# Kernel optimization log

Hardware: AMD Instinct MI355X
Metric: run time of the kernel (lower is better)

## Reference

```python
"""Two-layer hybrid residual trunk for a streaming encoder (chunk-causal, CHUNK = 64).

Layer 0 (even): one combined input projection whose columns are split between a
short gated convolution mixer (LFM2 / Hymba style) and forgetting attention
(FoX, per-head data-dependent cumulative log-forget bias, QK-norm, causal,
swept in 128-query blocks). The two outputs are concatenated and sent through
one output projection.
Layer 1 (odd): Griffin / Hawk recurrent block (gelu gate branch times a
width-4 causal conv followed by RG-LRU, computed with an associative scan).
Every layer is followed by a PEER product-key expert-retrieval channel mixer
and a Gemma-3n style gated per-layer input embedding.

Inputs:  x (BATCH, SEQ, D_MODEL) float32, p (DEPTH, BATCH, SEQ, 256) float32,
         plus per-layer parameters stacked on a leading layer axis.
Output:  (BATCH, SEQ, D_MODEL) residual stream after DEPTH layers.
"""
import jax, jax.numpy as jnp
from jax import lax

D_MODEL = 1024
BATCH = 2
SEQ = 16384
DEPTH = 2

N_EVEN = (DEPTH + 1) // 2
N_ODD = DEPTH // 2
EPS = 1e-6

CONV_CH = D_MODEL // 2
CONV_W = 3
FOX_HEADS = 8
FOX_HEAD_DIM = 64
FOX_DIM = FOX_HEADS * FOX_HEAD_DIM
Q_BLOCK = 128
EVEN_IN = 3 * CONV_CH + 3 * FOX_DIM + FOX_HEADS
EVEN_SPLITS = (CONV_CH, 2 * CONV_CH, 3 * CONV_CH, 3 * CONV_CH + FOX_DIM,
               3 * CONV_CH + 2 * FOX_DIM, 3 * CONV_CH + 3 * FOX_DIM)

LRU_WIDTH = D_MODEL
LRU_HEADS = 8
LRU_BLOCK = LRU_WIDTH // LRU_HEADS
LRU_CONV_W = 4
LRU_C = 8.0

PEER_HEADS = 8
N_KEYS = 128
N_EXPERTS = N_KEYS * N_KEYS
PEER_TOPK = 16
QUERY_DIM = 256
HALF = QUERY_DIM // 2
TOKEN_BLOCK = 128

PLE_DIM = 256


def rms_norm(x, g):
    xf = x.astype(jnp.float32)
    y = xf * lax.rsqrt(jnp.mean(xf * xf, axis=-1, keepdims=True) + EPS)
    return (y * g.astype(jnp.float32)).astype(x.dtype)


def causal_conv(x, w):
    width = w.shape[0]
    s = x.shape[1]
    xp = jnp.pad(x, ((0, 0), (width - 1, 0), (0, 0)))
    y = xp[:, 0:s, :] * w[0]
    for k in range(1, width):
        y = y + xp[:, k:k + s, :] * w[k]
    return y


def forgetting_attention(q, k, v, log_f):
    b, s, h, dh = q.shape
    scale = dh ** -0.5
    fh = jnp.cumsum(log_f, axis=1).transpose(0, 2, 1)
    qh = q.transpose(0, 2, 1, 3)
    kh = k.transpose(0, 2, 1, 3)
    vh = v.transpose(0, 2, 1, 3)
    n_blk = s // Q_BLOCK

    def q_block(qi):
        start = qi * Q_BLOCK
        qb = lax.dynamic_slice_in_dim(qh, start, Q_BLOCK, axis=2).astype(jnp.float32)
        fq = lax.dynamic_slice_in_dim(fh, start, Q_BLOCK, axis=2)
        tq = start + jnp.arange(Q_BLOCK)

        def kv_step(kj, carry):
            m, l, acc = carry
            ks = kj * Q_BLOCK
            kb = lax.dynamic_slice_in_dim(kh, ks, Q_BLOCK, axis=2).astype(jnp.float32)
            vb = lax.dynamic_slice_in_dim(vh, ks, Q_BLOCK, axis=2).astype(jnp.float32)
            fk = lax.dynamic_slice_in_dim(fh, ks, Q_BLOCK, axis=2)
            tk = ks + jnp.arange(Q_BLOCK)
            sc = (jnp.einsum('bhqd,bhkd->bhqk', qb, kb) * scale
                  + fq[..., :, None] - fk[..., None, :])
            sc = jnp.where(tk[None, :] <= tq[:, None], sc, -jnp.inf)
            m_new = jnp.maximum(m, jnp.max(sc, axis=-1))
            pr = jnp.exp(sc - m_new[..., None])
            corr = jnp.exp(m - m_new)
            l = l * corr + jnp.sum(pr, axis=-1)
            acc = acc * corr[..., None] + jnp.einsum('bhqk,bhkd->bhqd', pr, vb)
            return m_new, l, acc

        init = (jnp.full((b, h, Q_BLOCK), -jnp.inf, jnp.float32),
                jnp.zeros((b, h, Q_BLOCK), jnp.float32),
                jnp.zeros((b, h, Q_BLOCK, dh), jnp.float32))
        _, l, acc = lax.fori_loop(0, qi + 1, kv_step, init)
        return acc / l[..., None]

    out = lax.map(q_block, jnp.arange(n_blk))
    out = out.transpose(1, 0, 3, 2, 4).reshape(b, s, h * dh)
    return out.astype(q.dtype)


def mix_even(hn, w_in, b_forget, conv_w, q_gain, k_gain, w_out):
    b, s, _ = hn.shape
    z = hn @ w_in
    gb, gc, xa, q, k, v, f = jnp.split(z, EVEN_SPLITS, axis=-1)
    ya = gb * causal_conv(gc * xa, conv_w)
    q = rms_norm(q.reshape(b, s, FOX_HEADS, FOX_HEAD_DIM), q_gain)
    k = rms_norm(k.reshape(b, s, FOX_HEADS, FOX_HEAD_DIM), k_gain)
    v = v.reshape(b, s, FOX_HEADS, FOX_HEAD_DIM)
    log_f = jax.nn.log_sigmoid(f.astype(jnp.float32) + b_forget.astype(jnp.float32))
    yb = forgetting_attention(q, k, v, log_f)
    return jnp.concatenate([ya, yb], axis=-1) @ w_out


def _lin_combine(c1, c2):
    a1, b1 = c1
    a2, b2 = c2
    return a1 * a2, a2 * b1 + b2


def mix_odd(hn, w_in, conv_w, conv_b, w_a, b_a, w_x, b_x, lru_param, w_out):
    b, s, _ = hn.shape
    gate, xr = jnp.split(hn @ w_in, 2, axis=-1)
    xr = causal_conv(xr, conv_w) + conv_b
    xb = xr.reshape(b, s, LRU_HEADS, LRU_BLOCK)
    r = jax.nn.sigmoid(jnp.einsum('bshi,hij->bshj', xb, w_a).reshape(b, s, LRU_WIDTH)
                       .astype(jnp.float32) + b_a.astype(jnp.float32))
    i = jax.nn.sigmoid(jnp.einsum('bshi,hij->bshj', xb, w_x).reshape(b, s, LRU_WIDTH)
                       .astype(jnp.float32) + b_x.astype(jnp.float32))
    log_a = -LRU_C * r * jax.nn.softplus(-lru_param.astype(jnp.float32))
    a = jnp.exp(log_a)
    mult = jnp.sqrt(-jnp.expm1(2.0 * log_a))
    u = mult * (i * xr.astype(jnp.float32))
    _, hs = lax.associative_scan(_lin_combine, (a, u), axis=1)
    y = hs.astype(hn.dtype) * jax.nn.gelu(gate)
    return y @ w_out


def peer(hn, w_query, sub_keys, expert_u, expert_v):
    b, s, d = hn.shape
    tokens = hn.reshape(-1, TOKEN_BLOCK, d)

    def block(xt):
        t = xt.shape[0]
        q = (xt @ w_query).reshape(t, PEER_HEADS, 2, HALF)
        sc = jnp.einsum('thcd,ckd->thck', q, sub_keys).astype(jnp.float32)
        top_s, top_i = lax.top_k(sc, PEER_TOPK)
        cand = top_s[:, :, 0, :, None] + top_s[:, :, 1, None, :]
        best_s, best_c = lax.top_k(cand.reshape(t, PEER_HEADS, PEER_TOPK * PEER_TOPK), PEER_TOPK)
        i1 = jnp.take_along_axis(top_i[:, :, 0], best_c // PEER_TOPK, axis=-1)
        i2 = jnp.take_along_axis(top_i[:, :, 1], best_c % PEER_TOPK, axis=-1)
        idx = (i1 * N_KEYS + i2).reshape(t, PEER_HEADS * PEER_TOPK)
        g = jax.nn.softmax(best_s, axis=-1).reshape(t, PEER_HEADS * PEER_TOPK)
        u = expert_u[idx]
        v = expert_v[idx]
        act = jax.nn.gelu(jnp.einsum('td,tnd->tn', xt, u).astype(jnp.float32))
        return jnp.einsum('tn,tnd->td', (g * act).astype(xt.dtype), v)

    out = lax.map(block, tokens)
    return out.reshape(b, s, d)


def setup_inputs(seed: int = 0) -> dict:
    key = jax.random.key(seed)
    ks = jax.random.split(key, 32)

    def nrm(k, shape, fan_in):
        return jax.random.normal(k, shape, jnp.float32) * (fan_in ** -0.5)

    def gain(k, shape):
        return 1.0 + 0.05 * jax.random.normal(k, shape, jnp.float32)

    def small(k, shape):
        return 0.1 * jax.random.normal(k, shape, jnp.float32)

    rad = jax.random.uniform(ks[19], (N_ODD, LRU_WIDTH), jnp.float32, minval=0.9, maxval=0.999)
    base = rad ** (1.0 / LRU_C)
    lru_param = jnp.log(base) - jnp.log1p(-base)

    return {
        "x": jax.random.normal(ks[0], (BATCH, SEQ, D_MODEL), jnp.float32),
        "p": jax.random.normal(ks[1], (DEPTH, BATCH, SEQ, PLE_DIM), jnp.float32),
        "norm_mix": gain(ks[2], (DEPTH, D_MODEL)),
        "norm_ffn": gain(ks[3], (DEPTH, D_MODEL)),
        "norm_ple": gain(ks[4], (DEPTH, D_MODEL)),
        "even_w_in": nrm(ks[5], (N_EVEN, D_MODEL, EVEN_IN), D_MODEL),
        "even_b_forget": jax.random.uniform(ks[6], (N_EVEN, FOX_HEADS), jnp.float32, minval=1.0, maxval=6.0),
        "even_conv_w": nrm(ks[7], (N_EVEN, CONV_W, CONV_CH), CONV_W),
        "even_q_gain": gain(ks[8], (N_EVEN, FOX_HEAD_DIM)),
        "even_k_gain": gain(ks[9], (N_EVEN, FOX_HEAD_DIM)),
        "even_w_out": nrm(ks[10], (N_EVEN, CONV_CH + FOX_DIM, D_MODEL), CONV_CH + FOX_DIM),
        "odd_w_in": nrm(ks[11], (N_ODD, D_MODEL, 2 * LRU_WIDTH), D_MODEL),
        "odd_conv_w": nrm(ks[12], (N_ODD, LRU_CONV_W, LRU_WIDTH), LRU_CONV_W),
        "odd_conv_b": small(ks[13], (N_ODD, LRU_WIDTH)),
        "odd_w_a": nrm(ks[14], (N_ODD, LRU_HEADS, LRU_BLOCK, LRU_BLOCK), LRU_BLOCK),
        "odd_b_a": small(ks[15], (N_ODD, LRU_WIDTH)),
        "odd_w_x": nrm(ks[16], (N_ODD, LRU_HEADS, LRU_BLOCK, LRU_BLOCK), LRU_BLOCK),
        "odd_b_x": small(ks[17], (N_ODD, LRU_WIDTH)),
        "odd_lru_param": lru_param,
        "odd_w_out": nrm(ks[18], (N_ODD, LRU_WIDTH, D_MODEL), LRU_WIDTH),
        "peer_w_query": nrm(ks[20], (DEPTH, D_MODEL, PEER_HEADS * QUERY_DIM), D_MODEL),
        "peer_sub_keys": nrm(ks[21], (DEPTH, 2, N_KEYS, HALF), HALF),
        "peer_u": nrm(ks[22], (DEPTH, N_EXPERTS, D_MODEL), D_MODEL),
        "peer_v": nrm(ks[23], (DEPTH, N_EXPERTS, D_MODEL), D_MODEL),
        "ple_w_up": nrm(ks[24], (DEPTH, PLE_DIM, D_MODEL), PLE_DIM),
        "ple_w_gate": nrm(ks[25], (DEPTH, D_MODEL, D_MODEL), D_MODEL),
    }


def reference(x, p, norm_mix, norm_ffn, norm_ple, even_w_in, even_b_forget, even_conv_w,
              even_q_gain, even_k_gain, even_w_out, odd_w_in, odd_conv_w, odd_conv_b,
              odd_w_a, odd_b_a, odd_w_x, odd_b_x, odd_lru_param, odd_w_out,
              peer_w_query, peer_sub_keys, peer_u, peer_v, ple_w_up, ple_w_gate):
    h = x
    for layer in range(DEPTH):
        j = layer // 2
        hn = rms_norm(h, norm_mix[layer])
        if layer % 2 == 0:
            h = h + mix_even(hn, even_w_in[j], even_b_forget[j], even_conv_w[j],
                             even_q_gain[j], even_k_gain[j], even_w_out[j])
        else:
            h = h + mix_odd(hn, odd_w_in[j], odd_conv_w[j], odd_conv_b[j], odd_w_a[j],
                            odd_b_a[j], odd_w_x[j], odd_b_x[j], odd_lru_param[j], odd_w_out[j])
        h = h + peer(rms_norm(h, norm_ffn[layer]), peer_w_query[layer], peer_sub_keys[layer],
                     peer_u[layer], peer_v[layer])
        gate = jax.nn.sigmoid(rms_norm(h, norm_ple[layer]) @ ple_w_gate[layer])
        h = h + (p[layer] @ ple_w_up[layer]) * gate
    return h
```

## Files before the change

kernel.hip:

```cpp
#include <hip/hip_runtime.h>
#include <hip/hip_cooperative_groups.h>
#include <stdint.h>
#include <cstdio>
namespace cg = cooperative_groups;

typedef unsigned short bf16_t;
typedef short bf16x8 __attribute__((ext_vector_type(8)));
typedef float f32x16 __attribute__((ext_vector_type(16)));
typedef float f32x4 __attribute__((ext_vector_type(4)));
typedef unsigned u32x4 __attribute__((ext_vector_type(4)));
typedef unsigned u32x2 __attribute__((ext_vector_type(2)));
typedef float f32x2_t __attribute__((ext_vector_type(2)));
typedef __bf16 bf16x2_t __attribute__((ext_vector_type(2)));
#define DEV __device__ __forceinline__

constexpr int T_TOK = 32768, SEQ = 16384, DM = 1024, NPANEL = 256;
constexpr float EPS = 1e-6f, LOG2E = 1.4426950408889634f;
constexpr size_t MB = 1u << 20;
constexpr size_t WS_FLOC = 0;
constexpr size_t WS_PTOT = 1 * MB;
constexpr size_t WS_APROD = 2 * MB;
constexpr size_t WS_HEND = 3 * MB;
constexpr size_t WS_W = 4 * MB;
constexpr size_t W_IN0 = WS_W, W_OUT0 = WS_W + 6 * MB, W_IN1 = WS_W + 8 * MB, W_AX = WS_W + 12 * MB, W_OUT1 = WS_W + 13 * MB,
                 W_QB = WS_W + 15 * MB, W_SK = WS_W + 23 * MB, W_PT = WS_W + 24 * MB, W_UP = WS_W + 32 * MB, W_GATE = WS_W + 33 * MB;
constexpr size_t WS_TAB = 44 * MB;
constexpr size_t WS_PB = 172 * MB;
constexpr size_t WS_HN = 204 * MB;
constexpr size_t WS_Z = 268 * MB;
constexpr size_t WS_VT = 460 * MB;
constexpr size_t WS_END = 492 * MB;
constexpr size_t SLICE = 768 * 1024;

constexpr int LDS_BYTES = 131072;
constexpr int LROW = 144;
constexpr int G_B = 128 * LROW, G_STAGE = 384 * LROW;
constexpr int LDS_MISC = 2 * G_STAGE;

extern __shared__ __attribute__((aligned(16))) unsigned char smem[];

struct Params {
  const float *x, *p, *norm_mix, *norm_ffn, *norm_ple, *even_w_in, *even_b_forget, *even_conv_w, *even_q_gain, *even_k_gain, *even_w_out,
      *odd_w_in, *odd_conv_w, *odd_conv_b, *odd_w_a, *odd_b_a, *odd_w_x, *odd_b_x, *odd_lru, *odd_w_out,
      *peer_wq, *peer_sk, *peer_u, *peer_v, *ple_up, *ple_gate;
  float* out; unsigned char* ws;
};

DEV unsigned pk2(float lo, float hi) { f32x2_t v = {lo, hi}; bf16x2_t b = __builtin_convertvector(v, bf16x2_t); return __builtin_bit_cast(unsigned, b); }
DEV float bflo(unsigned u) { return __uint_as_float(u << 16); }
DEV float bfhi(unsigned u) { return __uint_as_float(u & 0xffff0000u); }
DEV float bf2f(bf16_t v) { return __uint_as_float((unsigned)v << 16); }
DEV bf16_t f2bf(float f) { return (bf16_t)(pk2(f, 0.f) & 0xffffu); }
DEV int tid_l() { int t = threadIdx.x; asm volatile("" : "+v"(t)); return t; }
DEV float wave_sum(float v) {
#pragma unroll
  for (int o = 1; o < 64; o <<= 1) v += __shfl_xor(v, o);
  return v;
}
DEV float gelu_tanh(float x) { const float u = 1.5957691216057308f * (x + 0.044715f * x * x * x); return x / (1.f + __expf(-u)); }
DEV float sigmoidf_(float x) { return 1.f / (1.f + __expf(-x)); }

DEV void gemm_kloop(f32x16 (&acc)[2][2], const bf16_t* A, int lda, const bf16_t* Bt, int ldb, int K) {
  const int tid = tid_l(), lane = tid & 63, wid = tid >> 6, wm = wid & 1, wn = wid >> 1, l32 = lane & 31, hi = lane >> 5;
  const int c = tid & 7, r = tid >> 3;
  const bf16_t* ga = A + (size_t)r * lda + c * 8;
  const bf16_t* gb = Bt + (size_t)r * ldb + c * 8;
  const int sa = r * LROW + c * 16, sb = G_B + r * LROW + c * 16;
  const int xa = (64 * wm + l32) * LROW + hi * 16, wb = G_B + (64 * wn + l32) * LROW + hi * 16;
  u32x4 ra[2], rb[4];
  const int nk = K >> 6;
  __syncthreads();
#pragma unroll
  for (int i = 0; i < 2; ++i) ra[i] = *(const u32x4*)(ga + (size_t)i * 64 * lda);
#pragma unroll
  for (int i = 0; i < 4; ++i) rb[i] = *(const u32x4*)(gb + (size_t)i * 64 * ldb);
#pragma unroll
  for (int i = 0; i < 2; ++i) *(u32x4*)(smem + sa + i * 64 * LROW) = ra[i];
#pragma unroll
  for (int i = 0; i < 4; ++i) *(u32x4*)(smem + sb + i * 64 * LROW) = rb[i];
  __syncthreads();
#pragma nounroll
  for (int kt = 0; kt < nk; ++kt) {
    const int st = (kt & 1) * G_STAGE;
    const bool more = kt + 1 < nk;
    if (more) {
      ga += 64; gb += 64;
#pragma unroll
      for (int i = 0; i < 2; ++i) ra[i] = *(const u32x4*)(ga + (size_t)i * 64 * lda);
#pragma unroll
      for (int i = 0; i < 4; ++i) rb[i] = *(const u32x4*)(gb + (size_t)i * 64 * ldb);
    }
#pragma unroll
    for (int ks = 0; ks < 4; ++ks) {
      bf16x8 xf[2], wf[2];
#pragma unroll
      for (int mb = 0; mb < 2; ++mb) xf[mb] = *(const bf16x8*)(smem + st + xa + mb * 32 * LROW + ks * 32);
#pragma unroll
      for (int nb = 0; nb < 2; ++nb) wf[nb] = *(const bf16x8*)(smem + st + wb + nb * 32 * LROW + ks * 32);
#pragma unroll
      for (int nb = 0; nb < 2; ++nb)
#pragma unroll
        for (int mb = 0; mb < 2; ++mb) acc[nb][mb] = __builtin_amdgcn_mfma_f32_32x32x16_bf16(wf[nb], xf[mb], acc[nb][mb], 0, 0, 0);
    }
    if (more) {
      const int so = st ^ G_STAGE;
#pragma unroll
      for (int i = 0; i < 2; ++i) *(u32x4*)(smem + so + sa + i * 64 * LROW) = ra[i];
#pragma unroll
      for (int i = 0; i < 4; ++i) *(u32x4*)(smem + so + sb + i * 64 * LROW) = rb[i];
    }
    __syncthreads();
  }
}
DEV void acc_zero(f32x16 (&acc)[2][2]) {
#pragma unroll
  for (int a = 0; a < 2; ++a)
#pragma unroll
    for (int b = 0; b < 2; ++b)
#pragma unroll
      for (int r = 0; r < 16; ++r) acc[a][b][r] = 0.f;
}
#define GEO const int tid = tid_l(), lane = tid & 63, wid = tid >> 6, wm = wid & 1, wn = wid >> 1, l32 = lane & 31, hi = lane >> 5; (void)wm; (void)wn; (void)l32; (void)hi; (void)lane; (void)wid;
#define FOR_ACC _Pragma("unroll") for (int nb = 0; nb < 2; ++nb) _Pragma("unroll") for (int mb = 0; mb < 2; ++mb) _Pragma("unroll") for (int rq = 0; rq < 4; ++rq)

DEV void transpose_job(const float* __restrict__ W, int K, int N, int ldw, bf16_t* Wt, int ldt) {
  float* tile = (float*)smem;
  const int tid = tid_l(); const int ntn = N >> 6, ntiles = (K >> 6) * ntn;
  for (int t = blockIdx.x; t < ntiles; t += gridDim.x) {
    const int k0 = (t / ntn) << 6, n0 = (t % ntn) << 6;
    __syncthreads();
#pragma unroll
    for (int q = 0; q < 2; ++q) {
      const int id = tid + q * 512, i = id >> 4, c4 = (id & 15) << 2;
      const f32x4 v = *(const f32x4*)(W + (size_t)(k0 + i) * ldw + n0 + c4);
      tile[i * 65 + c4 + 0] = v[0]; tile[i * 65 + c4 + 1] = v[1]; tile[i * 65 + c4 + 2] = v[2]; tile[i * 65 + c4 + 3] = v[3];
    }
    __syncthreads();
    const int n = tid >> 3, kc = (tid & 7) << 3;
    u32x4 o;
    o[0] = pk2(tile[(kc + 0) * 65 + n], tile[(kc + 1) * 65 + n]); o[1] = pk2(tile[(kc + 2) * 65 + n], tile[(kc + 3) * 65 + n]);
    o[2] = pk2(tile[(kc + 4) * 65 + n], tile[(kc + 5) * 65 + n]); o[3] = pk2(tile[(kc + 6) * 65 + n], tile[(kc + 7) * 65 + n]);
    *(u32x4*)(Wt + (size_t)(n0 + n) * ldt + k0 + kc) = o;
  }
  __syncthreads();
}
DEV void convert_job(const float* __restrict__ src, bf16_t* dst, size_t n) {
  const size_t stride = (size_t)gridDim.x * 512 * 8;
  for (size_t i = ((size_t)blockIdx.x * 512 + threadIdx.x) * 8; i < n; i += stride) {
    const f32x4 a = *(const f32x4*)(src + i), b = *(const f32x4*)(src + i + 4);
    u32x4 o; o[0] = pk2(a[0], a[1]); o[1] = pk2(a[2], a[3]); o[2] = pk2(b[0], b[1]); o[3] = pk2(b[2], b[3]);
    *(u32x4*)(dst + i) = o;
  }
}

DEV void convert_fp8_job(const float* __restrict__ src, unsigned char* dst, size_t n) {
  const size_t stride = (size_t)gridDim.x * 512 * 16;
  for (size_t i = ((size_t)blockIdx.x * 512 + threadIdx.x) * 16; i < n; i += stride) {
    u32x4 o;
#pragma unroll
    for (int q = 0; q < 4; ++q) {
      const f32x4 a = *(const f32x4*)(src + i + 4 * q);
      int d = __builtin_amdgcn_cvt_pk_fp8_f32(a[0] * 64.f, a[1] * 64.f, 0, false);
      d = __builtin_amdgcn_cvt_pk_fp8_f32(a[2] * 64.f, a[3] * 64.f, d, true);
      o[q] = (unsigned)d;
// ... 39 lines not shown
      for (int e = 0; e < 4; ++e) {
        const float* wp = P.even_w_in + (size_t)(j * 256 + lane * 4 + e) * 3080 + 3072;
        const f32x4 a = *(const f32x4*)wp, b = *(const f32x4*)(wp + 4);
        wfr[j][e][0] = a[0]; wfr[j][e][1] = a[1]; wfr[j][e][2] = a[2]; wfr[j][e][3] = a[3];
        wfr[j][e][4] = b[0]; wfr[j][e][5] = b[1]; wfr[j][e][6] = b[2]; wfr[j][e][7] = b[3];
      }
    }
  #pragma nounroll
  for (int i = 0; i < 16; ++i) {
      const size_t row = (size_t)(m0 + wid * 16 + i) * DM;
      f32x4 v[4]; float s = 0.f;
#pragma unroll
      for (int j = 0; j < 4; ++j) { v[j] = *(const f32x4*)(P.x + row + j * 256 + lane * 4); s += v[j][0] * v[j][0] + v[j][1] * v[j][1] + v[j][2] * v[j][2] + v[j][3] * v[j][3]; }
      const float rstd = rsqrtf(wave_sum(s) * (1.f / DM) + EPS);
      float fs[8];
#pragma unroll
      for (int h = 0; h < 8; ++h) fs[h] = 0.f;
#pragma unroll
      for (int j = 0; j < 4; ++j) {
        float hv[4];
#pragma unroll
        for (int e = 0; e < 4; ++e) {
          hv[e] = v[j][e] * rstd * g[j][e];
#pragma unroll
          for (int h = 0; h < 8; ++h) fs[h] += hv[e] * wfr[j][e][h];
        }
        u32x2 o; o[0] = pk2(hv[0], hv[1]); o[1] = pk2(hv[2], hv[3]);
        *(u32x2*)(hn + row + j * 256 + lane * 4) = o;
      }
#pragma unroll
      for (int h = 0; h < 8; ++h) fs[h] = wave_sum(fs[h]);
      if (lane < 8) {
        float f = fs[0];
#pragma unroll
        for (int h = 1; h < 8; ++h) f = (lane == h) ? fs[h] : f;
        const float xx = f + P.even_b_forget[lane];
        lf[(wid * 16 + i) * 8 + lane] = fminf(xx, 0.f) - log1pf(__expf(-fabsf(xx)));
      }
    }
  }
  __syncthreads();
  if (tid < 8) {
    const int b = m0 / SEQ, s0 = m0 % SEQ;
    float cum = 0.f; float* fo = floc + (size_t)(b * 8 + tid) * SEQ + s0;
    for (int t = 0; t < 128; ++t) { cum += lf[t * 8 + tid]; fo[t] = cum; }
    ptot[p * 8 + tid] = cum;
  }
  const bf16_t* wt = (const bf16_t*)(P.ws + W_IN0);
#pragma nounroll
  for (int nt = 0; nt < 12; ++nt) {
    f32x16 acc[2][2]; acc_zero(acc);
    gemm_kloop(acc, hn + (size_t)m0 * DM, DM, wt + (size_t)nt * 256 * DM, DM, DM);
    const int n0 = nt * 256;
    if (nt < 6) {
      FOR_ACC {
        const int tok = m0 + 64 * wm + 32 * mb + l32, col = n0 + 64 * wn + 32 * nb + 8 * rq + 4 * hi;
        u32x2 o; o[0] = pk2(acc[nb][mb][4 * rq], acc[nb][mb][4 * rq + 1]); o[1] = pk2(acc[nb][mb][4 * rq + 2], acc[nb][mb][4 * rq + 3]);
        *(u32x2*)(z + (size_t)tok * 3072 + col) = o;
      }
    } else if (nt < 10) {
      const bool isq = nt < 8;
      const float* gn = isq ? P.even_q_gain : P.even_k_gain;
      const float extra = isq ? 0.125f * LOG2E : 1.f;
#pragma unroll
      for (int mb = 0; mb < 2; ++mb) {
        float s = 0.f;
#pragma unroll
        for (int nb = 0; nb < 2; ++nb)
#pragma unroll
          for (int r = 0; r < 16; ++r) s += acc[nb][mb][r] * acc[nb][mb][r];
        s += __shfl_xor(s, 32);
        const float rstd = rsqrtf(s * (1.f / 64.f) + EPS) * extra;
        const int tok = m0 + 64 * wm + 32 * mb + l32;
#pragma unroll
        for (int nb = 0; nb < 2; ++nb)
#pragma unroll
          for (int rq = 0; rq < 4; ++rq) {
            const int cl = 32 * nb + 8 * rq + 4 * hi;
            const f32x4 gg = *(const f32x4*)(gn + cl);
            u32x2 o; o[0] = pk2(acc[nb][mb][4 * rq] * rstd * gg[0], acc[nb][mb][4 * rq + 1] * rstd * gg[1]);
            o[1] = pk2(acc[nb][mb][4 * rq + 2] * rstd * gg[2], acc[nb][mb][4 * rq + 3] * rstd * gg[3]);
            *(u32x2*)(z + (size_t)tok * 3072 + n0 + 64 * wn + cl) = o;
          }
      }
    } else {
      FOR_ACC {
        const int tok = m0 + 64 * wm + 32 * mb + l32, col = n0 + 64 * wn + 32 * nb + 8 * rq + 4 * hi - 2560;
        const int b = tok / SEQ, s = tok % SEQ;
#pragma unroll
        for (int e = 0; e < 4; ++e) vt[(size_t)(b * 512 + col + e) * SEQ + s] = f2bf(acc[nb][mb][4 * rq + e]);
      }
    }
  }
}
DEV void fold_unit(const Params& P, int u) {
  GEO
  const int l = u >> 6, jt = (u >> 3) & 7, hh = u & 7;
  const bf16_t* A = (const bf16_t*)(P.ws + W_QB) + (size_t)l * 1024 * 2048 + (size_t)(jt * 128) * 2048 + hh * 256;
  const bf16_t* Bt = (const bf16_t*)(P.ws + W_SK) + (size_t)l * 65536;
  bf16_t* wpt = (bf16_t*)(P.ws + W_PT);
  f32x16 acc[2][2]; acc_zero(acc);
  gemm_kloop(acc, A, 2048, Bt, 256, 256);
  FOR_ACC {
    const int j = jt * 128 + 64 * wm + 32 * mb + l32, n = 64 * wn + 32 * nb + 8 * rq + 4 * hi;
#pragma unroll
    for (int e = 0; e < 4; ++e) wpt[((size_t)l * 2048 + hh * 256 + n + e) * 1024 + j] = f2bf(acc[nb][mb][4 * rq + e]);
  }
}

constexpr int AT_K = 0, AT_V = 64 * LROW, AT_BIAS = 128 * LROW, AT_STG = 128 * LROW + 256;
constexpr int AT_GRP = 2 * AT_STG;
constexpr int AT_SUF = 2 * AT_GRP;
DEV int crow(int r, int hi) { return 8 * (r >> 2) + 4 * hi + (r & 3); }

DEV void attn_unit(const Params& P, int b, int qb, int hp) {
  const int tid = tid_l(), lane = tid & 63, wid = tid >> 6, l32 = lane & 31, hi = lane >> 5;
  const int g = wid >> 2, wq = wid & 3, h = 2 * hp + g, gt = tid & 255;
  const bf16_t* z = (const bf16_t*)(P.ws + WS_Z);
  const bf16_t* vt = (const bf16_t*)(P.ws + WS_VT);
  bf16_t* ycat = (bf16_t*)(P.ws + WS_HN);
  const float* fl = (const float*)(P.ws + WS_FLOC) + (size_t)(b * 8 + h) * SEQ;
  const float* ptot = (const float*)(P.ws + WS_PTOT);
  float* suf = (float*)(smem + AT_SUF) + g * 128;
  __syncthreads();
  float val = 0.f;
  if (gt < 128) { val = (gt < qb) ? ptot[(b * 128 + gt) * 8 + h] : 0.f; suf[gt] = val; }
#pragma nounroll
  for (int off = 1; off < 128; off <<= 1) {
    __syncthreads();
    float v2 = 0.f;
    if (gt < 128 && gt + off < 128) v2 = suf[gt + off];
    __syncthreads();
    if (gt < 128) { val += v2; suf[gt] = val; }
  }
  __syncthreads();
  const int tokq = b * SEQ + qb * 128 + wq * 32 + l32;
  bf16x8 qf[4];
// ... 174 lines not shown
}
DEV float sw32sum(float a, float b) { auto r = __builtin_amdgcn_permlane32_swap(__float_as_uint(a), __float_as_uint(b), false, false); return __uint_as_float(r[0]) + __uint_as_float(r[1]); }
DEV float sw16sum(float a, float b) { auto r = __builtin_amdgcn_permlane16_swap(__float_as_uint(a), __float_as_uint(b), false, false); return __uint_as_float(r[0]) + __uint_as_float(r[1]); }
template <int N> DEV float row_ror_add(float v) { return v + __uint_as_float((unsigned)__builtin_amdgcn_update_dpp(0, (int)__float_as_uint(v), 0x120 + N, 0xf, 0xf, false)); }
DEV float row_allsum(float v) { v = row_ror_add<8>(v); v = row_ror_add<4>(v); v = row_ror_add<2>(v); v = row_ror_add<1>(v); return v; }
DEV f32x2_t fp8x2(unsigned d, bool hiw) { return hiw ? __builtin_amdgcn_cvt_pk_f32_fp8((int)d, true) : __builtin_amdgcn_cvt_pk_f32_fp8((int)d, false); }
constexpr float TAB_SCALE = 64.f, TAB_INV = 1.f / 64.f;
DEV void peer_gather(const Params& P, int l, int m0, const int* idxs, const float* gs) {
  const int tid = tid_l(), lane = tid & 63, wid = tid >> 6;
  const unsigned char* U = P.ws + WS_TAB + (size_t)l * 32 * MB;
  const unsigned char* V = U + 16 * MB;
  bf16_t* hn = (bf16_t*)(P.ws + WS_HN);
  const float* gp = P.norm_ple + l * DM;
  const int row = lane >> 4, rmap = ((row & 1) << 1) | (row >> 1);
#pragma nounroll
  for (int i = 0; i < 16; ++i) {
    const int tt = wid * 16 + i; const size_t tok = (size_t)(m0 + tt);
    const u32x4 xa = *(const u32x4*)(hn + tok * DM + lane * 16), xb = *(const u32x4*)(hn + tok * DM + lane * 16 + 8);
    f32x2_t xp[8];
#pragma unroll
    for (int q = 0; q < 4; ++q) { xp[q] = (f32x2_t){bflo(xa[q]), bfhi(xa[q])}; xp[4 + q] = (f32x2_t){bflo(xb[q]), bfhi(xb[q])}; }
    const int myi0 = idxs[tt * 128 + lane], myi1 = idxs[tt * 128 + 64 + lane];
    f32x2_t acc[8];
#pragma unroll
    for (int q = 0; q < 8; ++q) acc[q] = (f32x2_t){0.f, 0.f};
    u32x4 ub0[8], vb0[8], ub1[8], vb1[8];
#define PG_ISSUE(UB, VB, e0_) do { const int isrc_ = ((e0_) < 64) ? myi0 : myi1; \
      _Pragma("unroll") for (int e = 0; e < 8; ++e) { const int idx_ = __builtin_amdgcn_readlane(isrc_, ((e0_) + e) & 63); \
        UB[e] = *(const u32x4*)(U + (size_t)idx_ * 1024 + lane * 16); VB[e] = *(const u32x4*)(V + (size_t)idx_ * 1024 + lane * 16); } } while (0)
#define PG_COMPUTE(UB, VB, e0_) do { float d_[8]; \
      _Pragma("unroll") for (int e = 0; e < 8; ++e) { f32x2_t s_ = {0.f, 0.f}; \
        _Pragma("unroll") for (int q = 0; q < 4; ++q) { s_ = __builtin_elementwise_fma(xp[2 * q], fp8x2(UB[e][q], false), s_); s_ = __builtin_elementwise_fma(xp[2 * q + 1], fp8x2(UB[e][q], true), s_); } \
        d_[e] = s_[0] + s_[1]; } \
      float s0_ = sw16sum(sw32sum(d_[0], d_[1]), sw32sum(d_[2], d_[3])); \
      float s1_ = sw16sum(sw32sum(d_[4], d_[5]), sw32sum(d_[6], d_[7])); \
      s0_ = row_allsum(s0_) * TAB_INV; s1_ = row_allsum(s1_) * TAB_INV; \
      const float w0_ = gs[tt * 128 + (e0_) + rmap] * gelu_tanh(s0_), w1_ = gs[tt * 128 + (e0_) + 4 + rmap] * gelu_tanh(s1_); \
      _Pragma("unroll") for (int e = 0; e < 8; ++e) { const int rw_ = (((e & 1) << 1) | ((e >> 1) & 1)) * 16; \
        const float we_ = __uint_as_float(__builtin_amdgcn_readlane(__float_as_uint((e < 4) ? w0_ : w1_), rw_)); const f32x2_t w2_ = {we_, we_}; \
        _Pragma("unroll") for (int q = 0; q < 4; ++q) { acc[2 * q] = __builtin_elementwise_fma(w2_, fp8x2(VB[e][q], false), acc[2 * q]); acc[2 * q + 1] = __builtin_elementwise_fma(w2_, fp8x2(VB[e][q], true), acc[2 * q + 1]); } } } while (0)
    PG_ISSUE(ub0, vb0, 0);
#pragma nounroll
    for (int e0 = 0; e0 < 128; e0 += 16) {
      PG_ISSUE(ub1, vb1, e0 + 8);
      PG_COMPUTE(ub0, vb0, e0);
      if (e0 + 16 < 128) PG_ISSUE(ub0, vb0, e0 + 16);
      PG_COMPUTE(ub1, vb1, e0 + 8);
    }
#undef PG_ISSUE
#undef PG_COMPUTE
    float* hrow = P.out + tok * DM + lane * 16;
    f32x4 hv[4]; float ss = 0.f;
#pragma unroll
    for (int q = 0; q < 4; ++q) {
      hv[q] = *(const f32x4*)(hrow + 4 * q);
      hv[q][0] += acc[2 * q][0] * TAB_INV; hv[q][1] += acc[2 * q][1] * TAB_INV; hv[q][2] += acc[2 * q + 1][0] * TAB_INV; hv[q][3] += acc[2 * q + 1][1] * TAB_INV;
      ss += hv[q][0] * hv[q][0] + hv[q][1] * hv[q][1] + hv[q][2] * hv[q][2] + hv[q][3] * hv[q][3];
      *(f32x4*)(hrow + 4 * q) = hv[q];
    }
    const float rstd = rsqrtf(wave_sum(ss) * (1.f / DM) + EPS);
    u32x4 oa, ob;
#pragma unroll
    for (int q = 0; q < 4; ++q) {
      const f32x4 g = *(const f32x4*)(gp + lane * 16 + 4 * q);
      const unsigned p0 = pk2(hv[q][0] * rstd * g[0], hv[q][1] * rstd * g[1]), p1 = pk2(hv[q][2] * rstd * g[2], hv[q][3] * rstd * g[3]);
      if (q < 2) { oa[2 * q] = p0; oa[2 * q + 1] = p1; } else { ob[2 * (q - 2)] = p0; ob[2 * (q - 2) + 1] = p1; }
    }
    *(u32x4*)(hn + tok * DM + lane * 16) = oa; *(u32x4*)(hn + tok * DM + lane * 16 + 8) = ob;
  }
}
DEV void resid_gemm(const Params& P, int m0, const bf16_t* A, const bf16_t* Wt, const float* base) {
  GEO
#pragma nounroll
  for (int nt = 0; nt < 4; ++nt) {
    f32x16 acc[2][2]; acc_zero(acc);
    gemm_kloop(acc, A + (size_t)m0 * DM, DM, Wt + (size_t)nt * 256 * DM, DM, DM);
    FOR_ACC {
      const int tok = m0 + 64 * wm + 32 * mb + l32, col = nt * 256 + 64 * wn + 32 * nb + 8 * rq + 4 * hi;
      f32x4 v = *(const f32x4*)(base + (size_t)tok * DM + col);
#pragma unroll
      for (int e = 0; e < 4; ++e) v[e] += acc[nb][mb][4 * rq + e];
      *(f32x4*)(P.out + (size_t)tok * DM + col) = v;
    }
  }
}
DEV void chain_peer_ple(const Params& P, int l, int p) {
  GEO
  const int m0 = p * 128;
  bf16_t* hn = (bf16_t*)(P.ws + WS_HN);
  unsigned char* slice = P.ws + WS_Z + (size_t)p * SLICE;
  float* scoresT = (float*)slice; int* idxs = (int*)(slice + 512 * 1024); float* gs = (float*)(slice + 576 * 1024);
  __syncthreads();
  panel_rmsnorm(P.out, P.norm_ffn + l * DM, hn, m0);
  const bf16_t* wpt = (const bf16_t*)(P.ws + W_PT) + (size_t)l * 2048 * 1024;
#pragma nounroll
  for (int hg = 0; hg < 2; ++hg) {
#pragma nounroll
  for (int nt = 0; nt < 4; ++nt) {
      f32x16 acc[2][2]; acc_zero(acc);
      gemm_kloop(acc, hn + (size_t)m0 * DM, DM, wpt + (size_t)((hg * 4 + nt) * 256) * DM, DM, DM);
      FOR_ACC {
        const int tr = 64 * wm + 32 * mb + l32, col = nt * 256 + 64 * wn + 32 * nb + 8 * rq + 4 * hi;
#pragma unroll
        for (int e = 0; e < 4; ++e) scoresT[(size_t)(col + e) * 128 + tr] = acc[nb][mb][4 * rq + e];
      }
    }
    __syncthreads();
    topk_group(hg, scoresT, idxs, gs);
    __syncthreads();
  }
  peer_gather(P, l, m0, idxs, gs);
  __syncthreads();
  const bf16_t* wg = (const bf16_t*)(P.ws + W_GATE) + (size_t)l * 1024 * 1024;
  const bf16_t* wu = (const bf16_t*)(P.ws + W_UP) + (size_t)l * 1024 * 256;
  const bf16_t* pb = (const bf16_t*)(P.ws + WS_PB) + ((size_t)l * T_TOK + m0) * 256;
#pragma nounroll
  for (int nt = 0; nt < 4; ++nt) {
    unsigned sg[2][2][8];
    {
      f32x16 ag[2][2]; acc_zero(ag);
      gemm_kloop(ag, hn + (size_t)m0 * DM, DM, wg + (size_t)nt * 256 * DM, DM, DM);
#pragma unroll
      for (int nb = 0; nb < 2; ++nb)
#pragma unroll
        for (int mb = 0; mb < 2; ++mb)
#pragma unroll
          for (int q = 0; q < 8; ++q) sg[nb][mb][q] = pk2(sigmoidf_(ag[nb][mb][2 * q]), sigmoidf_(ag[nb][mb][2 * q + 1]));
    }
    f32x16 au[2][2]; acc_zero(au);
    gemm_kloop(au, pb, 256, wu + (size_t)nt * 256 * 256, 256, 256);
    FOR_ACC {
      const int tok = m0 + 64 * wm + 32 * mb + l32, col = nt * 256 + 64 * wn + 32 * nb + 8 * rq + 4 * hi;
      f32x4 v = *(const f32x4*)(P.out + (size_t)tok * DM + col);
      v[0] += au[nb][mb][4 * rq + 0] * bflo(sg[nb][mb][2 * rq]); v[1] += au[nb][mb][4 * rq + 1] * bfhi(sg[nb][mb][2 * rq]);
      v[2] += au[nb][mb][4 * rq + 2] * bflo(sg[nb][mb][2 * rq + 1]); v[3] += au[nb][mb][4 * rq + 3] * bfhi(sg[nb][mb][2 * rq + 1]);
      *(f32x4*)(P.out + (size_t)tok * DM + col) = v;
    }
  }
  __syncthreads();
}

DEV void l1_inproj(const Params& P, int p) {
  GEO
  const int m0 = p * 128;
  bf16_t* hn = (bf16_t*)(P.ws + WS_HN);
  bf16_t* zz = (bf16_t*)(P.ws + WS_Z + (size_t)p * SLICE);
  panel_rmsnorm(P.out, P.norm_mix + DM, hn, m0);
  const bf16_t* wt = (const bf16_t*)(P.ws + W_IN1);
#pragma nounroll
  for (int nt = 0; nt < 8; ++nt) {
    f32x16 acc[2][2]; acc_zero(acc);
    gemm_kloop(acc, hn + (size_t)m0 * DM, DM, wt + (size_t)nt * 256 * DM, DM, DM);
    FOR_ACC {
      const int tr = 64 * wm + 32 * mb + l32, col = nt * 256 + 64 * wn + 32 * nb + 8 * rq + 4 * hi;
      u32x2 o; o[0] = pk2(acc[nb][mb][4 * rq], acc[nb][mb][4 * rq + 1]); o[1] = pk2(acc[nb][mb][4 * rq + 2], acc[nb][mb][4 * rq + 3]);
      *(u32x2*)(zz + (size_t)tr * 2048 + col) = o;
    }
  }
}
DEV void p4_panel(const Params& P, int p) {
  GEO
  const int m0 = p * 128, s0 = m0 % SEQ;
  bf16_t* xrc = (bf16_t*)(P.ws + WS_HN);
  const bf16_t* zz = (const bf16_t*)(P.ws + WS_Z + (size_t)p * SLICE);
  const bf16_t* zzp = (const bf16_t*)(P.ws + WS_Z + (size_t)(p - 1) * SLICE);
  bf16_t* la = (bf16_t*)(P.ws + WS_TAB + 64 * MB);
  bf16_t* ub = (bf16_t*)(P.ws + WS_Z + (size_t)p * SLICE + 512 * 1024);
  __syncthreads();
#pragma unroll
  for (int q = 0; q < 2; ++q) {
    const int ch = tid + q * 512;
    const float w0 = P.odd_conv_w[ch], w1 = P.odd_conv_w[1024 + ch], w2 = P.odd_conv_w[2048 + ch], w3 = P.odd_conv_w[3072 + ch], cb = P.odd_conv_b[ch];
    float x3 = 0.f, x2 = 0.f, x1 = 0.f;
    if (s0 > 0) { x3 = bf2f(zzp[(size_t)125 * 2048 + 1024 + ch]); x2 = bf2f(zzp[(size_t)126 * 2048 + 1024 + ch]); x1 = bf2f(zzp[(size_t)127 * 2048 + 1024 + ch]); }
    for (int t = 0; t < 128; ++t) {
      const float x0 = bf2f(zz[(size_t)t * 2048 + 1024 + ch]);
      xrc[(size_t)(m0 + t) * DM + ch] = f2bf(w0 * x3 + w1 * x2 + w2 * x1 + w3 * x0 + cb);
      x3 = x2; x2 = x1; x1 = x0;
    }
  }
  __syncthreads();
  const bf16_t* wax = (const bf16_t*)(P.ws + W_AX);
#pragma nounroll
  for (int h = 0; h < 8; ++h) {
    f32x16 acc[2][2]; acc_zero(acc);
    gemm_kloop(acc, xrc + (size_t)m0 * DM + h * 128, DM, wax + (size_t)h * 256 * 128, 128, 128);
#pragma unroll
    for (int rq = 0; rq < 4; ++rq) {
      const int ch = h * 128 + 32 * wn + 8 * rq + 4 * hi;
      const f32x4 ba = *(const f32x4*)(P.odd_b_a + ch), bx = *(const f32x4*)(P.odd_b_x + ch), lp = *(const f32x4*)(P.odd_lru + ch);
      float sp[4];
#pragma unroll
      for (int e = 0; e < 4; ++e) { const float nl = -lp[e]; sp[e] = fmaxf(nl, 0.f) + log1pf(__expf(-fabsf(nl))); }
#pragma unroll
      for (int mb = 0; mb < 2; ++mb) {
        const int tr = 64 * wm + 32 * mb + l32; const size_t tok = (size_t)(m0 + tr);
        const u32x2 xr = *(const u32x2*)(xrc + tok * DM + ch);
        const float xv[4] = {bflo(xr[0]), bfhi(xr[0]), bflo(xr[1]), bfhi(xr[1])};
        float lav[4], uv[4];
#pragma unroll
        for (int e = 0; e < 4; ++e) {
          const float rg = sigmoidf_(acc[0][mb][4 * rq + e] + ba[e]), ig = sigmoidf_(acc[1][mb][4 * rq + e] + bx[e]);
          lav[e] = -8.f * rg * sp[e];
          uv[e] = sqrtf(-expm1f(2.f * lav[e])) * (ig * xv[e]);
        }
        u32x2 o1, o2; o1[0] = pk2(lav[0], lav[1]); o1[1] = pk2(lav[2], lav[3]); o2[0] = pk2(uv[0], uv[1]); o2[1] = pk2(uv[2], uv[3]);
        *(u32x2*)(la + tok * DM + ch) = o1;
        *(u32x2*)(ub + (size_t)tr * DM + ch) = o2;
      }
    }
// ... 138 lines not shown
```

Baseline: 5.891 ms.

## Use direct global-to-LDS DMA with triple-buffered swizzled GEMM and LDS-staged epilogues

Rewrites the shared GEMM k-loop to load A/B tiles straight into LDS with global_load_lds. It uses a 3-stage ring with an XOR-swizzled layout in place of a padded layout, and waits on vmcnt before each barrier. This removes the register round-trip for staging and deepens prefetch. Epilogues for bf16 row outputs and fp32 residual adds now go through LDS, so each lane writes full coalesced 16-byte rows. In exchange the code uses more LDS, adds an extra LDS round-trip per epilogue, and relies on the DMA-to-LDS ordering being correct.

```diff
diff --git a/kernel.hip b/kernel.hip
--- a/kernel.hip
+++ b/kernel.hip
@@ -32,10 +32,11 @@
 constexpr size_t WS_END = 492 * MB;
 constexpr size_t SLICE = 768 * 1024;
 
-constexpr int LDS_BYTES = 131072;
 constexpr int LROW = 144;
-constexpr int G_B = 128 * LROW, G_STAGE = 384 * LROW;
-constexpr int LDS_MISC = 2 * G_STAGE;
+constexpr int GS_A = 0, GS_B = 16384, GS_STAGE = 49152;
+constexpr int LDS_MISC = 3 * GS_STAGE;
+constexpr int LDS_BYTES = LDS_MISC + 4096;
+typedef __attribute__((address_space(3))) unsigned lds_u32;
 
 extern __shared__ __attribute__((aligned(16))) unsigned char smem[];
 
@@ -61,55 +62,92 @@
 DEV float sigmoidf_(float x) { return 1.f / (1.f + __expf(-x)); }
 
 DEV void gemm_kloop(f32x16 (&acc)[2][2], const bf16_t* A, int lda, const bf16_t* Bt, int ldb, int K) {
+  const int tid = tid_l(), lane = tid & 63, wid = __builtin_amdgcn_readfirstlane(tid >> 6), wm = wid & 1, wn = wid >> 1, l32 = lane & 31, hi = lane >> 5;
+  const int lr = lane >> 3, lc = lane & 7;
+  const char* pa[2]; const char* pb[4];
+#pragma unroll
+  for (int i = 0; i < 2; ++i) { const int r = 8 * (wid + 8 * i) + lr; pa[i] = (const char*)A + ((size_t)r * lda + ((lc ^ ((r >> 1) & 7)) << 3)) * 2; }
+#pragma unroll
+  for (int i = 0; i < 4; ++i) { const int r = 8 * (wid + 8 * i) + lr; pb[i] = (const char*)Bt + ((size_t)r * ldb + ((lc ^ ((r >> 1) & 7)) << 3)) * 2; }
+  const int dsta = GS_A + wid * 1024, dstb = GS_B + wid * 1024;
+  const int sw = (l32 >> 1) & 7;
+  int xk[4], wk[4];
+#pragma unroll
+  for (int ks = 0; ks < 4; ++ks) { const int ko = ((2 * ks + hi) ^ sw) << 4; xk[ks] = GS_A + (64 * wm + l32) * 128 + ko; wk[ks] = GS_B + (64 * wn + l32) * 128 + ko; }
+  const int nk = K >> 6;
+#define GK_DMA(st_, kt_) do { \
+    _Pragma("unroll") for (int i = 0; i < 2; ++i) __builtin_amdgcn_global_load_lds((const unsigned*)(pa[i] + (size_t)(kt_) * 128), (lds_u32*)(smem + (st_) + dsta + i * 8192), 16, 0, 0); \
+    _Pragma("unroll") for (int i = 0; i < 4; ++i) __builtin_amdgcn_global_load_lds((const unsigned*)(pb[i] + (size_t)(kt_) * 128), (lds_u32*)(smem + (st_) + dstb + i * 8192), 16, 0, 0); } while (0)
+#define GK_COMPUTE(st_) do { \
+    _Pragma("unroll") for (int ks = 0; ks < 4; ++ks) { \
+      bf16x8 xf[2], wf[2]; \
+      _Pragma("unroll") for (int mb = 0; mb < 2; ++mb) xf[mb] = *(const bf16x8*)(smem + (st_) + xk[ks] + mb * 4096); \
+      _Pragma("unroll") for (int nb = 0; nb < 2; ++nb) wf[nb] = *(const bf16x8*)(smem + (st_) + wk[ks] + nb * 4096); \
+      _Pragma("unroll") for (int nb = 0; nb < 2; ++nb) \
+        _Pragma("unroll") for (int mb = 0; mb < 2; ++mb) acc[nb][mb] = __builtin_amdgcn_mfma_f32_32x32x16_bf16(wf[nb], xf[mb], acc[nb][mb], 0, 0, 0); } } while (0)
+#define GK_WAITBAR(N) do { asm volatile("s_waitcnt vmcnt(" #N ") lgkmcnt(0)" ::: "memory"); __builtin_amdgcn_s_barrier(); asm volatile("" ::: "memory"); } while (0)
+  __syncthreads();
+  GK_DMA(0, 0);
+  GK_DMA(GS_STAGE, 1);
+  GK_WAITBAR(6);
+  int stc = 0, std_ = 2 * GS_STAGE;
+#pragma nounroll
+  for (int kt = 0; kt < nk - 2; ++kt) {
+    GK_DMA(std_, kt + 2);
+    GK_COMPUTE(stc);
+    GK_WAITBAR(6);
+    stc = (stc == 2 * GS_STAGE) ? 0 : stc + GS_STAGE;
+    std_ = (std_ == 2 * GS_STAGE) ? 0 : std_ + GS_STAGE;
+  }
+  GK_COMPUTE(stc);
+  GK_WAITBAR(0);
+  stc = (stc == 2 * GS_STAGE) ? 0 : stc + GS_STAGE;
+  GK_COMPUTE(stc);
+  GK_WAITBAR(0);
+#undef GK_DMA
+#undef GK_COMPUTE
+#undef GK_WAITBAR
+}
+DEV void epi_resid_f32(const f32x16 (&acc)[2][2], const float* base, float* out, int m0, int n0) {
   const int tid = tid_l(), lane = tid & 63, wid = tid >> 6, wm = wid & 1, wn = wid >> 1, l32 = lane & 31, hi = lane >> 5;
-  const int c = tid & 7, r = tid >> 3;
-  const bf16_t* ga = A + (size_t)r * lda + c * 8;
-  const bf16_t* gb = Bt + (size_t)r * ldb + c * 8;
-  const int sa = r * LROW + c * 16, sb = G_B + r * LROW + c * 16;
-  const int xa = (64 * wm + l32) * LROW + hi * 16, wb = G_B + (64 * wn + l32) * LROW + hi * 16;
-  u32x4 ra[2], rb[4];
-  const int nk = K >> 6;
-  __syncthreads();
-#pragma unroll
-  for (int i = 0; i < 2; ++i) ra[i] = *(const u32x4*)(ga + (size_t)i * 64 * lda);
-#pragma unroll
-  for (int i = 0; i < 4; ++i) rb[i] = *(const u32x4*)(gb + (size_t)i * 64 * ldb);
-#pragma unroll
-  for (int i = 0; i < 2; ++i) *(u32x4*)(smem + sa + i * 64 * LROW) = ra[i];
-#pragma unroll
-  for (int i = 0; i < 4; ++i) *(u32x4*)(smem + sb + i * 64 * LROW) = rb[i];
-  __syncthreads();
-#pragma nounroll
-  for (int kt = 0; kt < nk; ++kt) {
-    const int st = (kt & 1) * G_STAGE;
-    const bool more = kt + 1 < nk;
-    if (more) {
-      ga += 64; gb += 64;
-#pragma unroll
-      for (int i = 0; i < 2; ++i) ra[i] = *(const u32x4*)(ga + (size_t)i * 64 * lda);
-#pragma unroll
-      for (int i = 0; i < 4; ++i) rb[i] = *(const u32x4*)(gb + (size_t)i * 64 * ldb);
-    }
-#pragma unroll
-    for (int ks = 0; ks < 4; ++ks) {
-      bf16x8 xf[2], wf[2];
-#pragma unroll
-      for (int mb = 0; mb < 2; ++mb) xf[mb] = *(const bf16x8*)(smem + st + xa + mb * 32 * LROW + ks * 32);
-#pragma unroll
-      for (int nb = 0; nb < 2; ++nb) wf[nb] = *(const bf16x8*)(smem + st + wb + nb * 32 * LROW + ks * 32);
-#pragma unroll
-      for (int nb = 0; nb < 2; ++nb)
-#pragma unroll
-        for (int mb = 0; mb < 2; ++mb) acc[nb][mb] = __builtin_amdgcn_mfma_f32_32x32x16_bf16(wf[nb], xf[mb], acc[nb][mb], 0, 0, 0);
-    }
-    if (more) {
-      const int so = st ^ G_STAGE;
-#pragma unroll
-      for (int i = 0; i < 2; ++i) *(u32x4*)(smem + so + sa + i * 64 * LROW) = ra[i];
-#pragma unroll
-      for (int i = 0; i < 4; ++i) *(u32x4*)(smem + so + sb + i * 64 * LROW) = rb[i];
-    }
-    __syncthreads();
+  unsigned char* wl = smem + wid * 8704;
+#pragma unroll
+  for (int mb = 0; mb < 2; ++mb) {
+#pragma unroll
+    for (int nb = 0; nb < 2; ++nb)
+#pragma unroll
+      for (int rq = 0; rq < 4; ++rq) {
+        f32x4 v; v[0] = acc[nb][mb][4 * rq]; v[1] = acc[nb][mb][4 * rq + 1]; v[2] = acc[nb][mb][4 * rq + 2]; v[3] = acc[nb][mb][4 * rq + 3];
+        *(f32x4*)(wl + l32 * 272 + (32 * nb + 8 * rq + 4 * hi) * 4) = v;
+      }
+    const size_t o0 = (size_t)(m0 + 64 * wm + 32 * mb + (lane >> 4)) * DM + n0 + 64 * wn + (lane & 15) * 4;
+    f32x4 v[8], bb[8];
+#pragma unroll
+    for (int it = 0; it < 8; ++it) bb[it] = *(const f32x4*)(base + o0 + (size_t)it * 4 * DM);
+#pragma unroll
+    for (int it = 0; it < 8; ++it) v[it] = *(const f32x4*)(wl + (it * 4 + (lane >> 4)) * 272 + (lane & 15) * 16);
+#pragma unroll
+    for (int it = 0; it < 8; ++it) *(f32x4*)(out + o0 + (size_t)it * 4 * DM) = v[it] + bb[it];
+  }
+}
+template <class F> DEV void epi_rows_bf16(const f32x16 (&acc)[2][2], F f) {
+  const int tid = tid_l(), lane = tid & 63, wid = tid >> 6, wm = wid & 1, wn = wid >> 1, l32 = lane & 31, hi = lane >> 5;
+  unsigned char* wl = smem + wid * 4608;
+#pragma unroll
+  for (int mb = 0; mb < 2; ++mb) {
+#pragma unroll
+    for (int nb = 0; nb < 2; ++nb)
+#pragma unroll
+      for (int rq = 0; rq < 4; ++rq) {
+        u32x2 o; o[0] = pk2(acc[nb][mb][4 * rq], acc[nb][mb][4 * rq + 1]); o[1] = pk2(acc[nb][mb][4 * rq + 2], acc[nb][mb][4 * rq + 3]);
+        *(u32x2*)(wl + l32 * LROW + (32 * nb + 8 * rq + 4 * hi) * 2) = o;
+      }
+#pragma unroll
+    for (int it = 0; it < 4; ++it) {
+      const int row = it * 8 + (lane >> 3), c8 = (lane & 7) * 8;
+      const u32x4 v = *(const u32x4*)(wl + row * LROW + c8 * 2);
+      f(64 * wm + 32 * mb + row, 64 * wn + c8, v);
+    }
   }
 }
 DEV void acc_zero(f32x16 (&acc)[2][2]) {
@@ -255,37 +293,31 @@
     f32x16 acc[2][2]; acc_zero(acc);
     gemm_kloop(acc, hn + (size_t)m0 * DM, DM, wt + (size_t)nt * 256 * DM, DM, DM);
     const int n0 = nt * 256;
-    if (nt < 6) {
-      FOR_ACC {
-        const int tok = m0 + 64 * wm + 32 * mb + l32, col = n0 + 64 * wn + 32 * nb + 8 * rq + 4 * hi;
-        u32x2 o; o[0] = pk2(acc[nb][mb][4 * rq], acc[nb][mb][4 * rq + 1]); o[1] = pk2(acc[nb][mb][4 * rq + 2], acc[nb][mb][4 * rq + 3]);
-        *(u32x2*)(z + (size_t)tok * 3072 + col) = o;
-      }
-    } else if (nt < 10) {
-      const bool isq = nt < 8;
-      const float* gn = isq ? P.even_q_gain : P.even_k_gain;
-      const float extra = isq ? 0.125f * LOG2E : 1.f;
-#pragma unroll
-      for (int mb = 0; mb < 2; ++mb) {
-        float s = 0.f;
-#pragma unroll
-        for (int nb = 0; nb < 2; ++nb)
-#pragma unroll
-          for (int r = 0; r < 16; ++r) s += acc[nb][mb][r] * acc[nb][mb][r];
-        s += __shfl_xor(s, 32);
-        const float rstd = rsqrtf(s * (1.f / 64.f) + EPS) * extra;
-        const int tok = m0 + 64 * wm + 32 * mb + l32;
-#pragma unroll
-        for (int nb = 0; nb < 2; ++nb)
-#pragma unroll
-          for (int rq = 0; rq < 4; ++rq) {
-            const int cl = 32 * nb + 8 * rq + 4 * hi;
-            const f32x4 gg = *(const f32x4*)(gn + cl);
-            u32x2 o; o[0] = pk2(acc[nb][mb][4 * rq] * rstd * gg[0], acc[nb][mb][4 * rq + 1] * rstd * gg[1]);
-            o[1] = pk2(acc[nb][mb][4 * rq + 2] * rstd * gg[2], acc[nb][mb][4 * rq + 3] * rstd * gg[3]);
-            *(u32x2*)(z + (size_t)tok * 3072 + n0 + 64 * wn + cl) = o;
-          }
-      }
+    if (nt < 10) {
+      if (nt >= 6) {
+        const bool isq = nt < 8;
+        const float* gn = isq ? P.even_q_gain : P.even_k_gain;
+        const float extra = isq ? 0.125f * LOG2E : 1.f;
+#pragma unroll
+        for (int mb = 0; mb < 2; ++mb) {
+          float s = 0.f;
+#pragma unroll
+          for (int nb = 0; nb < 2; ++nb)
+#pragma unroll
+            for (int r = 0; r < 16; ++r) s += acc[nb][mb][r] * acc[nb][mb][r];
+          s += __shfl_xor(s, 32);
+          const float rstd = rsqrtf(s * (1.f / 64.f) + EPS) * extra;
+#pragma unroll
+          for (int nb = 0; nb < 2; ++nb)
+#pragma unroll
+            for (int rq = 0; rq < 4; ++rq) {
+              const f32x4 gg = *(const f32x4*)(gn + 32 * nb + 8 * rq + 4 * hi);
+#pragma unroll
+              for (int e = 0; e < 4; ++e) acc[nb][mb][4 * rq + e] *= rstd * gg[e];
+            }
+        }
+      }
+      epi_rows_bf16(acc, [&](int tr, int cr, u32x4 v) { *(u32x4*)(z + (size_t)(m0 + tr) * 3072 + n0 + cr) = v; });
     } else {
       FOR_ACC {
         const int tok = m0 + 64 * wm + 32 * mb + l32, col = n0 + 64 * wn + 32 * nb + 8 * rq + 4 * hi - 2560;
@@ -566,8 +598,9 @@
     float* hrow = P.out + tok * DM + lane * 16;
     f32x4 hv[4]; float ss = 0.f;
 #pragma unroll
+    for (int q = 0; q < 4; ++q) hv[q] = *(const f32x4*)(hrow + 4 * q);
+#pragma unroll
     for (int q = 0; q < 4; ++q) {
-      hv[q] = *(const f32x4*)(hrow + 4 * q);
       hv[q][0] += acc[2 * q][0] * TAB_INV; hv[q][1] += acc[2 * q][1] * TAB_INV; hv[q][2] += acc[2 * q + 1][0] * TAB_INV; hv[q][3] += acc[2 * q + 1][1] * TAB_INV;
       ss += hv[q][0] * hv[q][0] + hv[q][1] * hv[q][1] + hv[q][2] * hv[q][2] + hv[q][3] * hv[q][3];
       *(f32x4*)(hrow + 4 * q) = hv[q];
@@ -589,13 +622,7 @@
   for (int nt = 0; nt < 4; ++nt) {
     f32x16 acc[2][2]; acc_zero(acc);
     gemm_kloop(acc, A + (size_t)m0 * DM, DM, Wt + (size_t)nt * 256 * DM, DM, DM);
-    FOR_ACC {
-      const int tok = m0 + 64 * wm + 32 * mb + l32, col = nt * 256 + 64 * wn + 32 * nb + 8 * rq + 4 * hi;
-      f32x4 v = *(const f32x4*)(base + (size_t)tok * DM + col);
-#pragma unroll
-      for (int e = 0; e < 4; ++e) v[e] += acc[nb][mb][4 * rq + e];
-      *(f32x4*)(P.out + (size_t)tok * DM + col) = v;
-    }
+    epi_resid_f32(acc, base, P.out, m0, nt * 256);
   }
 }
 DEV void chain_peer_ple(const Params& P, int l, int p) {
@@ -643,13 +670,13 @@
     }
     f32x16 au[2][2]; acc_zero(au);
     gemm_kloop(au, pb, 256, wu + (size_t)nt * 256 * 256, 256, 256);
-    FOR_ACC {
-      const int tok = m0 + 64 * wm + 32 * mb + l32, col = nt * 256 + 64 * wn + 32 * nb + 8 * rq + 4 * hi;
-      f32x4 v = *(const f32x4*)(P.out + (size_t)tok * DM + col);
-      v[0] += au[nb][mb][4 * rq + 0] * bflo(sg[nb][mb][2 * rq]); v[1] += au[nb][mb][4 * rq + 1] * bfhi(sg[nb][mb][2 * rq]);
-      v[2] += au[nb][mb][4 * rq + 2] * bflo(sg[nb][mb][2 * rq + 1]); v[3] += au[nb][mb][4 * rq + 3] * bfhi(sg[nb][mb][2 * rq + 1]);
-      *(f32x4*)(P.out + (size_t)tok * DM + col) = v;
-    }
+#pragma unroll
+    for (int nb = 0; nb < 2; ++nb)
+#pragma unroll
+      for (int mb = 0; mb < 2; ++mb)
+#pragma unroll
+        for (int q = 0; q < 8; ++q) { au[nb][mb][2 * q] *= bflo(sg[nb][mb][q]); au[nb][mb][2 * q + 1] *= bfhi(sg[nb][mb][q]); }
+    epi_resid_f32(au, P.out, P.out, m0, nt * 256);
   }
   __syncthreads();
 }
@@ -665,11 +692,7 @@
   for (int nt = 0; nt < 8; ++nt) {
     f32x16 acc[2][2]; acc_zero(acc);
     gemm_kloop(acc, hn + (size_t)m0 * DM, DM, wt + (size_t)nt * 256 * DM, DM, DM);
-    FOR_ACC {
-      const int tr = 64 * wm + 32 * mb + l32, col = nt * 256 + 64 * wn + 32 * nb + 8 * rq + 4 * hi;
-      u32x2 o; o[0] = pk2(acc[nb][mb][4 * rq], acc[nb][mb][4 * rq + 1]); o[1] = pk2(acc[nb][mb][4 * rq + 2], acc[nb][mb][4 * rq + 3]);
-      *(u32x2*)(zz + (size_t)tr * 2048 + col) = o;
-    }
+    epi_rows_bf16(acc, [&](int tr, int cr, u32x4 v) { *(u32x4*)(zz + (size_t)tr * 2048 + nt * 256 + cr) = v; });
   }
 }
 DEV void p4_panel(const Params& P, int p) {
```

Result: faster. 5.540 ms (-6.0%).
